# Kernel tuning notes

Measured on AMD Instinct MI355X. Metric: run time of the kernel, lower is better.

Reference implementation:

```python
import math
import jax, jax.numpy as jnp
from jax import lax

D_MODEL = 1024
BATCH = 8
SEQ = 8192
DEPTH = 2

GRID_W = 64
CTX_LEN = 256
N_MIXERS = 2
N_RWKV = (DEPTH + N_MIXERS - 1) // N_MIXERS
N_MLA = DEPTH // N_MIXERS
NORM_EPS = 1e-6
RWKV_HEAD = 64
RWKV_HEADS = D_MODEL // RWKV_HEAD
DECAY_LORA = 64
ICLR_LORA = 64
GN_EPS = 64e-5
N_DIR = 2
MLA_HEADS = 16
QK_NOPE = 64
QK_ROPE = 32
V_HEAD = 64
Q_LORA = 384
KV_LORA = 256
MLA_GATE = MLA_HEADS * V_HEAD
MLA_IN = Q_LORA + KV_LORA + QK_ROPE + MLA_GATE
ROPE_THETA = 10000.0
Q_BLOCK = 128


def rmsnorm(x, g, eps=NORM_EPS):
    xf = x.astype(jnp.float32)
    y = xf * lax.rsqrt(jnp.mean(xf * xf, axis=-1, keepdims=True) + eps)
    return (y * g.astype(jnp.float32)).astype(x.dtype)


def centred_shift(h):
    prev = jnp.pad(h[:, :-1], ((0, 0), (1, 0), (0, 0)))
    nxt = jnp.pad(h[:, 1:], ((0, 0), (0, 1), (0, 0)))
    return 0.5 * (prev + nxt) - h


def rwkv_prepare(h, mu, w_in, w0, w1, w2, a0, a1, a2, k_k, k_a):
    B, T, D = h.shape
    xx = centred_shift(h)
    lerp = lambda j: h + xx * mu[j]
    heads = lambda t: t.reshape(t.shape[:-1] + (RWKV_HEADS, RWKV_HEAD))
    r = heads(lerp(0) @ w_in[0])
    k = heads(lerp(1) @ w_in[1])
    v = heads(lerp(2) @ w_in[2])
    gate = lerp(3) @ w_in[3]
    xw, xa = lerp(4), lerp(5)
    wpre = w0[:, None, None, :] + jnp.einsum('nbtr,nrd->nbtd', jnp.tanh(jnp.einsum('btd,ndr->nbtr', xw, w1)), w2)
    wpre = wpre.astype(jnp.float32)
    logw = heads(-jnp.exp(-jax.nn.softplus(-wpre) - 0.5))
    a = heads(jax.nn.sigmoid(a0[:, None, None, :] + jnp.einsum('nbtr,nrd->nbtd', jnp.einsum('btd,ndr->nbtr', xa, a1), a2)))
    kkf = (k * k_k.reshape(RWKV_HEADS, RWKV_HEAD)).astype(jnp.float32)
    kk = (kkf / jnp.maximum(jnp.linalg.norm(kkf, axis=-1, keepdims=True), 1e-12)).astype(h.dtype)
    k_dir = k[None] * (1.0 + (a - 1.0) * k_a.reshape(RWKV_HEADS, RWKV_HEAD))
    b = kk[None] * a
    return r, logw, k_dir, v, -kk, b, gate


def orient_shared(t):
    return jnp.stack([t, jnp.flip(t, 1)])


def orient_dir(t):
    return jnp.stack([t[0], jnp.flip(t[1], 1)])


def wkv_scan(r, logw, k, v, a, b, s0):
    tm = lambda t: jnp.moveaxis(t.astype(jnp.float32), 2, 0)

    def step(s, inp):
        r_t, lw_t, k_t, v_t, a_t, b_t = inp
        sa = jnp.einsum('dbhij,dbhj->dbhi', s, a_t)
        s = s * jnp.exp(lw_t)[..., None, :] + sa[..., None] * b_t[..., None, :] + v_t[..., None] * k_t[..., None, :]
        return s, jnp.einsum('dbhij,dbhj->dbhi', s, r_t)

    s_fin, y = lax.scan(step, s0, (tm(r), tm(logw), tm(k), tm(v), tm(a), tm(b)))
    return jnp.moveaxis(y, 0, 2), s_fin


def rwkv_run(prep, s0):
    r, logw, k_dir, v, a_vec, b, gate = prep
    return wkv_scan(orient_shared(r), orient_dir(logw), orient_dir(k_dir), orient_shared(v),
                    orient_shared(a_vec), orient_dir(b), s0)


def rwkv_readout(y, prep, r_k, lnx_g, lnx_b, w_out):
    r, logw, k_dir, v, a_vec, b, gate = prep
    B, T, D = gate.shape
    yf = y[0] + jnp.flip(y[1], 1)
    mean = jnp.mean(yf, axis=-1, keepdims=True)
    var = jnp.mean(jnp.square(yf - mean), axis=-1, keepdims=True)
    yn = ((yf - mean) * lax.rsqrt(var + GN_EPS)).reshape(B, T, D).astype(gate.dtype) * lnx_g + lnx_b
    bonus = jnp.sum(r[None] * k_dir * r_k, axis=(0, -1))[..., None] * v
    o = (yn + bonus.reshape(B, T, D)) * jax.nn.silu(gate)
    return o @ w_out


def rwkv_mixer(h_x, h_c, mu, w_in, w0, w1, w2, a0, a1, a2, k_k, k_a, r_k, lnx_g, lnx_b, w_out, need_ctx):
    B = h_x.shape[0]
    p_c = rwkv_prepare(h_c, mu, w_in, w0, w1, w2, a0, a1, a2, k_k, k_a)
    p_x = rwkv_prepare(h_x, mu, w_in, w0, w1, w2, a0, a1, a2, k_k, k_a)
    s0 = jnp.zeros((N_DIR, B, RWKV_HEADS, RWKV_HEAD, RWKV_HEAD), jnp.float32)
    y_c, s_c = rwkv_run(p_c, s0)
    y_x, _ = rwkv_run(p_x, s_c)
    d_x = rwkv_readout(y_x, p_x, r_k, lnx_g, lnx_b, w_out)
    d_c = rwkv_readout(y_c, p_c, r_k, lnx_g, lnx_b, w_out) if need_ctx else None
    return d_x, d_c


def axial_rope_angles(T, rows):
    row = jnp.broadcast_to(jnp.arange(rows)[:, None], (rows, GRID_W)).reshape(T).astype(jnp.float32)
    col = jnp.broadcast_to(jnp.arange(GRID_W)[None, :], (rows, GRID_W)).reshape(T).astype(jnp.float32)
    n_axis = QK_ROPE // 2
    inv = 1.0 / (ROPE_THETA ** (jnp.arange(0, n_axis, 2, dtype=jnp.float32) / n_axis))
    ang = jnp.concatenate([row[:, None] * inv, col[:, None] * inv], axis=-1)
    return jnp.cos(ang), jnp.sin(ang)


def apply_rope(x, cos, sin):
    half = QK_ROPE // 2
    x1, x2 = x[..., :half], x[..., half:]
    c = cos[:, None, :].astype(x.dtype)
    s = sin[:, None, :].astype(x.dtype)
    return jnp.concatenate([x1 * c - x2 * s, x1 * s + x2 * c], axis=-1)


def mla_project(h, w_in, q_norm_g, w_qb, kv_norm_g, w_kvb, cos=None, sin=None):
    B, T, D = h.shape
    p = h @ w_in
    q_c, kv_c, k_pe, gate = jnp.split(p, [Q_LORA, Q_LORA + KV_LORA, Q_LORA + KV_LORA + QK_ROPE], axis=-1)
    q = (rmsnorm(q_c, q_norm_g) @ w_qb).reshape(B, T, MLA_HEADS, QK_NOPE + QK_ROPE)
    kv = (rmsnorm(kv_c, kv_norm_g) @ w_kvb).reshape(B, T, MLA_HEADS, QK_NOPE + V_HEAD)
    q_nope, q_pe = q[..., :QK_NOPE], q[..., QK_NOPE:]
    k_nope, v = kv[..., :QK_NOPE], kv[..., QK_NOPE:]
    k_pe = k_pe[:, :, None, :]
    if cos is not None:
        q_pe = apply_rope(q_pe, cos, sin)
        k_pe = apply_rope(k_pe, cos, sin)
    q = jnp.concatenate([q_nope, q_pe], axis=-1)
    k = jnp.concatenate([k_nope, jnp.broadcast_to(k_pe, (B, T, MLA_HEADS, QK_ROPE))], axis=-1)
    return q, k, v, gate


def attend(q, k, v):
    s = jnp.einsum('bqhd,bkhd->bhqk', q, k, preferred_element_type=jnp.float32) * (1.0 / math.sqrt(QK_NOPE + QK_ROPE))
    p = jax.nn.softmax(s, axis=-1).astype(v.dtype)
    return jnp.einsum('bhqk,bkhd->bqhd', p, v, preferred_element_type=jnp.float32).astype(q.dtype)


def mla_mixer(h_x, h_c, cos, sin, w_in, q_norm_g, w_qb, kv_norm_g, w_kvb, w_out, need_ctx):
    B, T, D = h_x.shape
    L = h_c.shape[1]
    q_x, k_x, v_x, g_x = mla_project(h_x, w_in, q_norm_g, w_qb, kv_norm_g, w_kvb, cos, sin)
    q_c, k_c, v_c, g_c = mla_project(h_c, w_in, q_norm_g, w_qb, kv_norm_g, w_kvb)
    k_all = jnp.concatenate([k_x, k_c], axis=1)
    v_all = jnp.concatenate([v_x, v_c], axis=1)
    qb = q_x.reshape(B, T // Q_BLOCK, Q_BLOCK, MLA_HEADS, QK_NOPE + QK_ROPE).swapaxes(0, 1)
    o = lax.map(lambda qblk: attend(qblk, k_all, v_all), qb)
    o = o.swapaxes(0, 1).reshape(B, T, MLA_GATE)
    d_x = (o * jax.nn.silu(g_x)) @ w_out
    d_c = None
    if need_ctx:
        o_c = attend(q_c, k_c, v_c).reshape(B, L, MLA_GATE)
        d_c = (o_c * jax.nn.silu(g_c)) @ w_out
    return d_x, d_c


def setup_inputs(seed: int = 0) -> dict:
    key = jax.random.key(seed)
    ks = iter(jax.random.split(key, 40))
    nrm = lambda shape, scale: scale * jax.random.normal(next(ks), shape, jnp.float32)
    D, NR, NM = D_MODEL, N_RWKV, N_MLA
    return {
        'x': nrm((BATCH, SEQ, D), 1.0),
        'c': nrm((BATCH, D), 1.0),
        'ctx': nrm((BATCH, CTX_LEN, D), 1.0),
        'c_ctx': nrm((D,), 1.0),
        'norm_g': 1.0 + nrm((DEPTH, D), 0.05),
        'mod_w': nrm((DEPTH, D, 3 * D), 0.5 * D ** -0.5),
        'mod_b': nrm((DEPTH, 3 * D), 0.05),
        'rwkv_mu': jax.random.uniform(next(ks), (NR, 6, D), jnp.float32),
        'rwkv_w_in': nrm((NR, 4, D, D), D ** -0.5),
        'rwkv_w0': jax.random.uniform(next(ks), (NR, N_DIR, D), jnp.float32, -6.0, -1.0),
        'rwkv_w1': nrm((NR, N_DIR, D, DECAY_LORA), D ** -0.5),
        'rwkv_w2': nrm((NR, N_DIR, DECAY_LORA, D), 0.5 * DECAY_LORA ** -0.5),
        'rwkv_a0': nrm((NR, N_DIR, D), 0.1),
        'rwkv_a1': nrm((NR, N_DIR, D, ICLR_LORA), D ** -0.5),
        'rwkv_a2': nrm((NR, N_DIR, ICLR_LORA, D), 0.5 * ICLR_LORA ** -0.5),
        'rwkv_k_k': 0.85 + nrm((NR, D), 0.05),
        'rwkv_k_a': 1.0 + nrm((NR, D), 0.05),
        'rwkv_r_k': nrm((NR, RWKV_HEADS, RWKV_HEAD), 0.1),
        'rwkv_lnx_g': 1.0 + nrm((NR, D), 0.05),
        'rwkv_lnx_b': nrm((NR, D), 0.02),
        'rwkv_w_out': nrm((NR, D, D), D ** -0.5),
        'mla_w_in': nrm((NM, D, MLA_IN), D ** -0.5),
        'mla_q_norm_g': 1.0 + nrm((NM, Q_LORA), 0.05),
        'mla_w_qb': nrm((NM, Q_LORA, MLA_HEADS * (QK_NOPE + QK_ROPE)), Q_LORA ** -0.5),
        'mla_kv_norm_g': 1.0 + nrm((NM, KV_LORA), 0.05),
        'mla_w_kvb': nrm((NM, KV_LORA, MLA_HEADS * (QK_NOPE + V_HEAD)), KV_LORA ** -0.5),
        'mla_w_out': nrm((NM, MLA_GATE, D), MLA_GATE ** -0.5),
        'final_g': 1.0 + nrm((D,), 0.05),
    }


def reference(x, c, ctx, c_ctx, norm_g, mod_w, mod_b, rwkv_mu, rwkv_w_in, rwkv_w0, rwkv_w1, rwkv_w2,
              rwkv_a0, rwkv_a1, rwkv_a2, rwkv_k_k, rwkv_k_a, rwkv_r_k, rwkv_lnx_g, rwkv_lnx_b, rwkv_w_out,
              mla_w_in, mla_q_norm_g, mla_w_qb, mla_kv_norm_g, mla_w_kvb, mla_w_out, final_g):
    T = x.shape[1]
    ROWS = T // GRID_W
    cos, sin = axial_rope_angles(T, ROWS)
    for i in range(DEPTH):
        last = i == DEPTH - 1
        mod_x = jax.nn.silu(c) @ mod_w[i] + mod_b[i]
        mod_c = jax.nn.silu(c_ctx) @ mod_w[i] + mod_b[i]
        sh_x, sc_x, g_x = jnp.split(mod_x[:, None, :], 3, axis=-1)
        sh_c, sc_c, g_c = jnp.split(mod_c, 3, axis=-1)
        h_x = rmsnorm(x, norm_g[i]) * (1.0 + sc_x) + sh_x
        h_c = rmsnorm(ctx, norm_g[i]) * (1.0 + sc_c) + sh_c
        j = i // N_MIXERS
        if i % N_MIXERS == 0:
            d_x, d_c = rwkv_mixer(h_x, h_c, rwkv_mu[j], rwkv_w_in[j], rwkv_w0[j], rwkv_w1[j], rwkv_w2[j],
                                  rwkv_a0[j], rwkv_a1[j], rwkv_a2[j], rwkv_k_k[j], rwkv_k_a[j], rwkv_r_k[j],
                                  rwkv_lnx_g[j], rwkv_lnx_b[j], rwkv_w_out[j], not last)
        else:
            d_x, d_c = mla_mixer(h_x, h_c, cos, sin, mla_w_in[j], mla_q_norm_g[j], mla_w_qb[j],
                                 mla_kv_norm_g[j], mla_w_kvb[j], mla_w_out[j], not last)
        x = x + g_x * d_x
        if not last:
            ctx = ctx + g_c * d_c
    return rmsnorm(x, final_g)
```

## Files before the change

### kernel.hip

```cpp
#include <hip/hip_runtime.h>
#include <hip/hip_cooperative_groups.h>
#include <cstdio>
#include <cstdint>
namespace cg = cooperative_groups;

typedef unsigned short bf16_t;
typedef short bf16x8 __attribute__((ext_vector_type(8)));
typedef short s16x4 __attribute__((ext_vector_type(4)));
typedef float f32x16 __attribute__((ext_vector_type(16)));
typedef float f32x4 __attribute__((ext_vector_type(4)));
typedef float f32x2 __attribute__((ext_vector_type(2)));
typedef unsigned u32x4 __attribute__((ext_vector_type(4)));
typedef unsigned u32x2 __attribute__((ext_vector_type(2)));

constexpr int D = 1024, NB = 8, T = 8192, L = 256, TL = T + L, NTOK = NB * TL;
constexpr int NTHR = 512;

constexpr size_t U = (size_t)NTOK * 1024 * 2;
constexpr size_t OFF_H = 0, OFF_R = U, OFF_K = 2 * U, OFF_V = 3 * U, OFF_G = 4 * U, OFF_Y0 = 5 * U, OFF_Y1 = 6 * U;
constexpr size_t OFF_LORA = 7 * U;
constexpr size_t OFF_BONUS = OFF_LORA + (size_t)NTOK * 256 * 2;
constexpr size_t OFF_WIN0 = OFF_BONUS + (size_t)2 * NTOK * 16 * 4;
constexpr size_t OFF_WOUT0 = OFF_WIN0 + (size_t)4352 * 1024 * 2;
constexpr size_t OFF_WIN1 = OFF_WOUT0 + (size_t)1024 * 1024 * 2;
// ... 403 lines not shown
  float mu[4][16];
#pragma unroll
  for (int j = 0; j < 4; ++j)
#pragma unroll
    for (int i = 0; i < 4; ++i) {
      const f32x4 m4 = *(const f32x4*)(p.in[7] + j * 1024 + i * 256 + lane * 4);
      mu[j][4 * i] = m4[0]; mu[j][4 * i + 1] = m4[1]; mu[j][4 * i + 2] = m4[2]; mu[j][4 * i + 3] = m4[3];
    }
  float hp[16], hc[16], hn[16];
  RowX xa, xb, xc;
  if (r0 > 0) { ld_row(p, r0 - 1, lane, xc); }
  ld_row(p, r0, lane, xa);
  if (r0 + 1 < NTOK) ld_row(p, r0 + 1, lane, xb);
  if (r0 > 0) fin_row(mod, g4, lane, xc, hp);
  else {
#pragma unroll
    for (int e = 0; e < 16; ++e) hp[e] = 0.f;
  }
  fin_row(mod, g4, lane, xa, hc);
  xa = xb;
  if (r0 + 2 < NTOK) ld_row(p, r0 + 2, lane, xb);
  for (int n = r0; n < r1; ++n) {
    const int t = n % TL;
    if (n + 3 < NTOK) ld_row(p, n + 3, lane, xc);
    if (n + 1 < NTOK) fin_row(mod, g4, lane, xa, hn);
    else {
#pragma unroll
      for (int e = 0; e < 16; ++e) hn[e] = 0.f;
    }
    const float fp = (t != 0 && t != T) ? 0.5f : 0.f, fn = (t != T - 1 && t != TL - 1) ? 0.5f : 0.f;
#pragma unroll
    for (int i = 0; i < 4; ++i) st_bf16x4_nt(H + (size_t)n * 1024 + i * 256 + lane * 4, hc[4 * i], hc[4 * i + 1], hc[4 * i + 2], hc[4 * i + 3]);
#pragma unroll
    for (int j = 0; j < 4; ++j) {
      bf16_t* dst = lerp_base(p, j, n) + (size_t)n * 1024 + lane * 4;
#pragma unroll
      for (int i = 0; i < 4; ++i) {
        float o[4];
#pragma unroll
        for (int e = 0; e < 4; ++e) { const float c = hc[4 * i + e]; o[e] = c + (fp * hp[4 * i + e] + fn * hn[4 * i + e] - c) * mu[j][4 * i + e]; }
        st_bf16x4_nt(dst + i * 256, o[0], o[1], o[2], o[3]);
      }
    }
#pragma unroll
    for (int e = 0; e < 16; ++e) { hp[e] = hc[e]; hc[e] = hn[e]; }
    xa = xb; xb = xc;
  }
}

__device__ void phase_final(float* out, const float* fg) {
  const int lane = threadIdx.x & 63, gw = blockIdx.x * 8 + (threadIdx.x >> 6), nw = gridDim.x * 8;
  f32x4 g4[4];
#pragma unroll
  for (int i = 0; i < 4; ++i) g4[i] = *(const f32x4*)(fg + i * 256 + lane * 4);
  f32x4 va[4], vb[4];
  if (gw < NB * T) {
#pragma unroll
    for (int i = 0; i < 4; ++i) va[i] = *(const f32x4*)(out + (size_t)gw * D + i * 256 + lane * 4); }
  for (int n = gw; n < NB * T; n += nw) {
    if (n + nw < NB * T) {
#pragma unroll
      for (int i = 0; i < 4; ++i) vb[i] = *(const f32x4*)(out + (size_t)(n + nw) * D + i * 256 + lane * 4); }
    float ss = 0.f;
#pragma unroll
    for (int i = 0; i < 4; ++i) ss += va[i][0] * va[i][0] + va[i][1] * va[i][1] + va[i][2] * va[i][2] + va[i][3] * va[i][3];
    ss = wave_sum(ss);
    const float rstd = rsqrtf(ss * (1.f / 1024.f) + 1e-6f);
#pragma unroll
    for (int i = 0; i < 4; ++i) {
      f32x4 o;
#pragma unroll
      for (int e = 0; e < 4; ++e) o[e] = va[i][e] * rstd * g4[i][e];
      *(f32x4*)(out + (size_t)n * D + i * 256 + lane * 4) = o;
    }
#pragma unroll
    for (int i = 0; i < 4; ++i) va[i] = vb[i];
  }
}

__device__ __forceinline__ int scan_row(int g, int d, int b) {
  if (g < L) { const int tt = d ? (L - 1 - g) : g; return b * TL + T + tt; }
  g -= L; const int tt = d ? (T - 1 - g) : g; return b * TL + tt;
}
constexpr int SC_WD = 0, SC_AR = 8192, SC_BK = SC_AR + 33 * 256, SC_VV = SC_BK + 32768, SC_BUF = SC_VV + 8192;
constexpr int SC_IC = 2 * SC_BUF, SC_YB = SC_IC + 8192, SC_DUMP = SC_YB + 2 * 33 * 256, SC_END = SC_DUMP + 256;
#define MFMA16(a, b, c) __builtin_amdgcn_mfma_f32_16x16x32_bf16((a), (b), (c), 0, 0, 0)
struct ScCoef { u32x4 a0, a1; u32x4 k0, k1, k2, k3; float vi; };
__device__ __forceinline__ ScCoef sc_ld(const char* buf, int t, int arOff, int wOff, int bkOff, int vOff) {
  ScCoef c;
  const char* ar = buf + SC_AR + t * 256 + arOff;
  c.a0 = *(const u32x4*)(ar); c.a1 = *(const u32x4*)(ar + 64);
  const char* bk = buf + SC_BK + t * 1024 + bkOff;
  c.k0 = *(const u32x4*)(bk); c.k1 = *(const u32x4*)(bk + 256); c.k2 = *(const u32x4*)(bk + 512); c.k3 = *(const u32x4*)(bk + 768);
  c.vi = *(const float*)(buf + SC_VV + t * 256 + vOff);
  return c;
}
__device__ void phase_scan(const Params& p, char* lds) {
  unsigned char* ws = p.ws;
  const int tid = threadIdx.x, lane = tid & 63, wid = __builtin_amdgcn_readfirstlane(tid >> 6), r32 = lane & 31, hi = lane >> 5;
  const bf16_t* Rg = (const bf16_t*)(ws + OFF_R); const bf16_t* Kg = (const bf16_t*)(ws + OFF_K); const bf16_t* Vg = (const bf16_t*)(ws + OFF_V);
  const bf16_t* Lg = (const bf16_t*)(ws + OFF_LORA);
  constexpr int NCH = TL / 32;
  for (int sidx = blockIdx.x; sidx < 256; sidx += gridDim.x) {
    const int d = sidx >> 7, b = (sidx >> 4) & 7, h = sidx & 15;
    bf16_t* Yg = (bf16_t*)(ws + (d ? OFF_Y1 : OFF_Y0));
    if (wid < 4) {
      const int cw = wid, c16 = lane & 15, q = lane >> 4;
      const int arOff = (c16 & 1) * 128 + q * 16, wOff = q * 16, bkOff = c16 * 16, vOff = (cw * 16 + c16) * 4;
      f32x4 St0 = {0.f, 0.f, 0.f, 0.f}, St1 = St0, St2 = St0, St3 = St0;
      __syncthreads();
      __syncthreads();
      for (int c = 0; c < NCH; ++c) {
        const char* buf = lds + (c & 1) * SC_BUF;
        char* yb = (q == 0) ? (lds + SC_YB + (c & 1) * (33 * 256) + (cw * 16 + c16) * 4) : (lds + SC_DUMP + lane * 4);
        const int ystride = (q == 0) ? 256 : 0;
        ScCoef cur = sc_ld(buf, 0, arOff, wOff, bkOff, vOff);
#pragma unroll 1
        for (int half = 0; half < 2; ++half) {
#pragma unroll 4
          for (int tt = 0; tt < 16; ++tt) {
            const int t = half * 16 + tt;
            const ScCoef nxt = sc_ld(buf, t + 1, arOff, wOff, bkOff, vOff);
            u32x4 b1 = {cvtpk(St0[0], St0[1]), cvtpk(St0[2], St0[3]), cvtpk(St1[0], St1[1]), cvtpk(St1[2], St1[3])};
            u32x4 b2 = {cvtpk(St2[0], St2[1]), cvtpk(St2[2], St2[3]), cvtpk(St3[0], St3[1]), cvtpk(St3[2], St3[3])};
            f32x4 out = {0.f, 0.f, 0.f, 0.f};
            out = MFMA16(*(bf16x8*)&cur.a0, *(bf16x8*)&b1, out);
            out = MFMA16(*(bf16x8*)&cur.a1, *(bf16x8*)&b2, out);
            u32x4 bu = {q == 0 ? cvtpk(out[0], cur.vi) : 0u, 0u, 0u, 0u};
            St0 = MFMA16(*(bf16x8*)&cur.k0, *(bf16x8*)&bu, St0);
            St1 = MFMA16(*(bf16x8*)&cur.k1, *(bf16x8*)&bu, St1);
            St2 = MFMA16(*(bf16x8*)&cur.k2, *(bf16x8*)&bu, St2);
            St3 = MFMA16(*(bf16x8*)&cur.k3, *(bf16x8*)&bu, St3);
            *(float*)(yb + t * ystride) = out[1];
            cur = nxt;
          }
          if (half == 1) {
            u32x4 b1 = {cvtpk(St0[0], St0[1]), cvtpk(St0[2], St0[3]), cvtpk(St1[0], St1[1]), cvtpk(St1[2], St1[3])};
            u32x4 b2 = {cvtpk(St2[0], St2[1]), cvtpk(St2[2], St2[3]), cvtpk(St3[0], St3[1]), cvtpk(St3[2], St3[3])};
            f32x4 out = {0.f, 0.f, 0.f, 0.f};
            out = MFMA16(*(bf16x8*)&cur.a0, *(bf16x8*)&b1, out);
            out = MFMA16(*(bf16x8*)&cur.a1, *(bf16x8*)&b2, out);
            *(float*)(yb + 32 * ystride) = out[1];
            const char* pw = buf + SC_WD + 31 * 256 + wOff;
            St0 *= *(const f32x4*)(pw); St1 *= *(const f32x4*)(pw + 64); St2 *= *(const f32x4*)(pw + 128); St3 *= *(const f32x4*)(pw + 192);
          }
          __syncthreads();
        }
      }
    } else {
      const int pw = wid - 4, ptid = tid - 256;
      const int pstep = ptid >> 3, j0 = (ptid & 7) * 8;
      const int apos0 = (j0 >> 5) * 32 + (((j0 & 31) & 15) >> 2) * 8 + 4 * ((j0 & 31) >> 4), apos1 = apos0 + 8;
      float* Bg = (float*)(ws + OFF_BONUS) + (size_t)d * NTOK * 16;
      float kkc[8], kac[8], rkc[8];
#pragma unroll
      for (int e = 0; e < 8; ++e) { kkc[e] = p.in[15][h * 64 + j0 + e]; kac[e] = p.in[16][h * 64 + j0 + e]; rkc[e] = p.in[17][h * 64 + j0 + e]; }
      const int mat = pw >> 1, jh = pw & 1;
      bf16x8 w2f[4]; float bias;
      {
        const float* W2 = (mat ? p.in[14] : p.in[11]) + (size_t)d * 64 * 1024;
#pragma unroll
        for (int ks = 0; ks < 4; ++ks) {
          u32x4 w;
#pragma unroll
          for (int qq = 0; qq < 4; ++qq) {
            const int r0 = ks * 16 + 8 * hi + 2 * qq;
            w[qq] = cvtpk(W2[(size_t)r0 * 1024 + h * 64 + jh * 32 + r32], W2[(size_t)(r0 + 1) * 1024 + h * 64 + jh * 32 + r32]);
          }
          w2f[ks] = *(bf16x8*)&w;
        }
        bias = (mat ? p.in[12] : p.in[9])[d * 1024 + h * 64 + jh * 32 + r32];
      }
      u32x4 pR, pK, pV; bf16x8 pl[4];
      float kk[8], kr[8], rr[8];
      float* IC = (float*)(lds + SC_IC);
      auto prefetch = [&](int c) {
        const size_t row = (size_t)scan_row(c * 32 + pstep, d, b) * 1024 + h * 64 + j0;
        pR = *(const u32x4*)(Rg + row); pK = *(const u32x4*)(Kg + row); pV = *(const u32x4*)(Vg + row);
        const size_t lrow = (size_t)scan_row(c * 32 + r32, d, b);
#pragma unroll
        for (int ks = 0; ks < 4; ++ks) pl[ks] = *(const bf16x8*)(Lg + lrow * 256 + mat * 128 + d * 64 + ks * 16 + hi * 8);
      };
      auto stageA = [&](int c) {
        char* buf = lds + (c & 1) * SC_BUF;
        float* Wd = (float*)(buf + SC_WD); float* Vv = (float*)(buf + SC_VV); bf16_t* AR = (bf16_t*)(buf + SC_AR);
        f32x16 acc;
#pragma unroll
        for (int r = 0; r < 16; ++r) acc[r] = 0.f;
#pragma unroll
        for (int ks = 0; ks < 4; ++ks) acc = MFMA(pl[ks], w2f[ks], acc);
        if (mat == 0) {
          float c[16];
#pragma unroll
          for (int r = 0; r < 16; ++r) c[r] = -0.6065306597126334f * __builtin_amdgcn_rcpf(1.f + __expf(-(acc[r] + bias)));
#pragma unroll
          for (int g = 0; g < 4; ++g) { c[4 * g + 1] += c[4 * g]; c[4 * g + 2] += c[4 * g + 1]; c[4 * g + 3] += c[4 * g + 2]; }
          float run = 0.f;
#pragma unroll
          for (int g = 0; g < 4; ++g) {
            const float own = c[4 * g + 3];
            auto rr2 = __builtin_amdgcn_permlane32_swap(__float_as_uint(own), __float_as_uint(own), false, false);
            const float both = __uint_as_float(rr2[0]) + __uint_as_float(rr2[1]), partner = both - own;
            const float off = hi ? run + partner : run;
#pragma unroll
            for (int e = 0; e < 4; ++e) Wd[crow(4 * g + e, hi) * 64 + jh * 32 + r32] = __expf(off + c[4 * g + e]);
            run += both;
          }
        } else {
#pragma unroll
          for (int r = 0; r < 16; ++r) IC[crow(r, hi) * 64 + jh * 32 + r32] = __builtin_amdgcn_rcpf(1.f + __expf(-(acc[r] + bias)));
        }
        float ss = 0.f;
#pragma unroll
        for (int w = 0; w < 4; ++w) {
          rr[2 * w] = lo16(pR[w]); rr[2 * w + 1] = hi16(pR[w]);
          kr[2 * w] = lo16(pK[w]); kr[2 * w + 1] = hi16(pK[w]);
        }
        f32x4 v0 = {lo16(pV[0]), hi16(pV[0]), lo16(pV[1]), hi16(pV[1])}, v1 = {lo16(pV[2]), hi16(pV[2]), lo16(pV[3]), hi16(pV[3])};
        *(f32x4*)(Vv + pstep * 64 + j0) = v0; *(f32x4*)(Vv + pstep * 64 + j0 + 4) = v1;
#pragma unroll
        for (int e = 0; e < 8; ++e) { kk[e] = kr[e] * kkc[e]; ss += kk[e] * kk[e]; }
        ss = red8(ss);
        const float inv = rsqrtf(fmaxf(ss, 1e-24f));
#pragma unroll
        for (int e = 0; e < 8; ++e) kk[e] *= inv;
      };
      auto stageB = [&](int c) {
        char* buf = lds + (c & 1) * SC_BUF;
        u32x4* BK = (u32x4*)(buf + SC_BK); bf16_t* AR = (bf16_t*)(buf + SC_AR);
        const f32x4 i0 = *(const f32x4*)(IC + pstep * 64 + j0), i1 = *(const f32x4*)(IC + pstep * 64 + j0 + 4);
        const float ic[8] = {i0[0], i0[1], i0[2], i0[3], i1[0], i1[1], i1[2], i1[3]};
        const float* Pt = (const float*)(buf + SC_WD) + pstep * 64 + j0;
        const f32x4 pt0 = *(const f32x4*)(Pt), pt1 = *(const f32x4*)(Pt + 4);
        f32x4 pm0 = {1.f, 1.f, 1.f, 1.f}, pm1 = pm0;
        if (pstep > 0) { pm0 = *(const f32x4*)(Pt - 64); pm1 = *(const f32x4*)(Pt - 60); }
        const float pt[8] = {pt0[0], pt0[1], pt0[2], pt0[3], pt1[0], pt1[1], pt1[2], pt1[3]};
        const float pm[8] = {pm0[0], pm0[1], pm0[2], pm0[3], pm1[0], pm1[1], pm1[2], pm1[3]};
        { u32x2 lo = {cvtpk(-kk[0] * pm[0], -kk[1] * pm[1]), cvtpk(-kk[2] * pm[2], -kk[3] * pm[3])}, hi2 = {cvtpk(-kk[4] * pm[4], -kk[5] * pm[5]), cvtpk(-kk[6] * pm[6], -kk[7] * pm[7])};
          *(u32x2*)(AR + pstep * 128 + apos0) = lo; *(u32x2*)(AR + pstep * 128 + apos1) = hi2; }
        { u32x2 lo = {cvtpk(rr[0] * pt[0], rr[1] * pt[1]), cvtpk(rr[2] * pt[2], rr[3] * pt[3])}, hi2 = {cvtpk(rr[4] * pt[4], rr[5] * pt[5]), cvtpk(rr[6] * pt[6], rr[7] * pt[7])};
          *(u32x2*)(AR + (pstep + 1) * 128 + 64 + apos0) = lo; *(u32x2*)(AR + (pstep + 1) * 128 + 64 + apos1) = hi2; }
        float bs = 0.f;
#pragma unroll
        for (int e = 0; e < 8; ++e) {
          const float kd = kr[e] * (1.f + (ic[e] - 1.f) * kac[e]);
          const float ip = __builtin_amdgcn_rcpf(pt[e]);
          u32x4 slot = {cvtpk(kk[e] * ic[e] * ip, kd * ip), 0u, 0u, 0u};
          BK[pstep * 64 + j0 + e] = slot;
          bs += rr[e] * kd * rkc[e];
        }
        bs = red8(bs);
        if ((ptid & 7) == 0) Bg[(size_t)scan_row(c * 32 + pstep, d, b) * 16 + h] = bs;
      };
      auto writeout = [&](int c) {
        const float* Yb = (const float*)(lds + SC_YB + (c & 1) * (33 * 256)) + (pstep + 1) * 64 + j0;
        const f32x4 y0 = *(const f32x4*)(Yb), y1 = *(const f32x4*)(Yb + 4);
        u32x4 w = {cvtpk(y0[0], y0[1]), cvtpk(y0[2], y0[3]), cvtpk(y1[0], y1[1]), cvtpk(y1[2], y1[3])};
        *(u32x4*)(Yg + (size_t)scan_row(c * 32 + pstep, d, b) * 1024 + h * 64 + j0) = w;
      };
      prefetch(0);
      stageA(0);
      __syncthreads();
      stageB(0);
      prefetch(1);
      __syncthreads();
      for (int c = 0; c < NCH; ++c) {
        if (c >= 1) writeout(c - 1);
        if (c + 1 < NCH) stageA(c + 1);
        __syncthreads();
        if (c + 1 < NCH) { stageB(c + 1); if (c + 2 < NCH) prefetch(c + 2); }
        __syncthreads();
      }
      writeout(NCH - 1);
    }
    __syncthreads();
  }
}

__device__ void phase_readout(const Params& p) {
  unsigned char* ws = p.ws;
  const bf16_t* Y0 = (const bf16_t*)(ws + OFF_Y0); const bf16_t* Y1 = (const bf16_t*)(ws + OFF_Y1); const bf16_t* Vg = (const bf16_t*)(ws + OFF_V);
  bf16_t* G = (bf16_t*)(ws + OFF_G);
  const float* B0 = (const float*)(ws + OFF_BONUS); const float* B1 = B0 + (size_t)NTOK * 16;
  const int lane = threadIdx.x & 63, gw = blockIdx.x * 8 + (threadIdx.x >> 6), nw = gridDim.x * 8;
  const int c0 = lane * 16, hd = lane >> 2;
  float lg[16], lb[16];
#pragma unroll
  for (int e = 0; e < 16; ++e) { lg[e] = p.in[18][c0 + e]; lb[e] = p.in[19][c0 + e]; }
  struct RowIn { u32x4 a[2], b[2], v[2], g[2]; float b0, b1; };
  auto ldr = [&](int n, RowIn& r) {
    const size_t o = (size_t)n * 1024 + c0;
#pragma unroll
    for (int q = 0; q < 2; ++q) { r.a[q] = *(const u32x4*)(Y0 + o + 8 * q); r.b[q] = *(const u32x4*)(Y1 + o + 8 * q); r.v[q] = *(const u32x4*)(Vg + o + 8 * q); r.g[q] = *(const u32x4*)(G + o + 8 * q); }
    r.b0 = B0[(size_t)n * 16 + hd]; r.b1 = B1[(size_t)n * 16 + hd];
  };
  RowIn cur, nxt;
  if (gw < NTOK) ldr(gw, cur);
  for (int n = gw; n < NTOK; n += nw) {
    if (n + nw < NTOK) ldr(n + nw, nxt);
    const size_t o = (size_t)n * 1024 + c0;
    float y[16], v[16], g[16];
#pragma unroll
    for (int q = 0; q < 2; ++q) {
#pragma unroll
      for (int w = 0; w < 4; ++w) {
        y[8 * q + 2 * w] = lo16(cur.a[q][w]) + lo16(cur.b[q][w]); y[8 * q + 2 * w + 1] = hi16(cur.a[q][w]) + hi16(cur.b[q][w]);
        v[8 * q + 2 * w] = lo16(cur.v[q][w]); v[8 * q + 2 * w + 1] = hi16(cur.v[q][w]);
        g[8 * q + 2 * w] = lo16(cur.g[q][w]); g[8 * q + 2 * w + 1] = hi16(cur.g[q][w]);
      }
    }
    float s = 0.f;
#pragma unroll
    for (int e = 0; e < 16; ++e) s += y[e];
    s += dpp_f(s, 0); s += dpp_f(s, 1);
    const float mean = s * (1.f / 64.f);
    float q2 = 0.f;
#pragma unroll
    for (int e = 0; e < 16; ++e) { const float dlt = y[e] - mean; q2 += dlt * dlt; }
    q2 += dpp_f(q2, 0); q2 += dpp_f(q2, 1);
    const float rs = rsqrtf(q2 * (1.f / 64.f) + 64e-5f);
    const float bonus = cur.b0 + cur.b1;
    float r[16];
#pragma unroll
    for (int e = 0; e < 16; ++e) {
      const float yn = (y[e] - mean) * rs * lg[e] + lb[e];
      r[e] = (yn + bonus * v[e]) * (g[e] * sigmoidf_(g[e]));
    }
    u32x4 w0 = {cvtpk(r[0], r[1]), cvtpk(r[2], r[3]), cvtpk(r[4], r[5]), cvtpk(r[6], r[7])};
    u32x4 w1 = {cvtpk(r[8], r[9]), cvtpk(r[10], r[11]), cvtpk(r[12], r[13]), cvtpk(r[14], r[15])};
    *(u32x4*)(G + o) = w0; *(u32x4*)(G + o + 8) = w1;
    cur = nxt;
  }
}

constexpr int AT_SHMV = 16384, AT_KROW = 208, AT_SHMK = 64 * AT_KROW;
constexpr int AT_KOFF = 2 * AT_SHMV, AT_WOFF = AT_KOFF + 2 * AT_SHMK;
#define SBAR() __builtin_amdgcn_sched_barrier(0)
__device__ __forceinline__ void at_partialSM(f32x16& p0, f32x16& p1, float& m_reg, float& alpha, bool force) {
  float pm = p0[0];
#pragma unroll
  for (int r = 1; r < 16; ++r) pm = fmaxf(pm, p0[r]);
#pragma unroll
  for (int r = 0; r < 16; ++r) pm = fmaxf(pm, p1[r]);
  { auto rr = __builtin_amdgcn_permlane32_swap(__float_as_uint(pm), __float_as_uint(pm), false, false);
    pm = fmaxf(__uint_as_float(rr[0]), __uint_as_float(rr[1])); }
  if (__builtin_expect(!force && __all(pm <= AT_THR * 1.4426950408889634f), 1)) { alpha = 1.f; }
  else {
    const float dlt = force ? pm : fmaxf(pm, 0.f);
    alpha = force ? 1.f : __builtin_amdgcn_exp2f(-dlt); m_reg += dlt;
#pragma unroll
    for (int r = 0; r < 16; ++r) { p0[r] -= dlt; p1[r] -= dlt; }
  }
#pragma unroll
// ... 307 lines not shown
```

Before: 7.806 ms.

## Block the RWKV scan into 4-step chunks with intra-block triangular corrections

The sequential scan warps now advance the state four timesteps per iteration instead of one. Producer warps precompute, with small MFMAs, the intra-block pairwise scalar coefficients (a·b and r·k dot products) into a new LDS region, so the four state updates can be applied as one rank-4 MFMA update plus scalar triangular corrections. This cuts the serial MFMA dependency chain per chunk roughly fourfold, at the cost of more LDS traffic, extra producer-side work and a restructured LDS layout. The producer's global prefetch is also moved into stageA to overlap better, and scan-side barriers drop from per-half to per-four-blocks.

```diff
diff --git a/kernel.hip b/kernel.hip
--- a/kernel.hip
+++ b/kernel.hip
@@ -509,18 +509,19 @@
   if (g < L) { const int tt = d ? (L - 1 - g) : g; return b * TL + T + tt; }
   g -= L; const int tt = d ? (T - 1 - g) : g; return b * TL + tt;
 }
-constexpr int SC_WD = 0, SC_AR = 8192, SC_BK = SC_AR + 33 * 256, SC_VV = SC_BK + 32768, SC_BUF = SC_VV + 8192;
-constexpr int SC_IC = 2 * SC_BUF, SC_YB = SC_IC + 8192, SC_DUMP = SC_YB + 2 * 33 * 256, SC_END = SC_DUMP + 256;
+constexpr int SC_P = 0, SC_ARA = 8192, SC_ARR = SC_ARA + 4096, SC_BK = SC_ARR + 4096, SC_SCAL = SC_BK + 8192, SC_VV = SC_SCAL + 1024, SC_BUF = SC_VV + 8192;
+constexpr int SC_IC = 2 * SC_BUF, SC_SCR = SC_IC + 8192, SC_YB = SC_SCR + 16384, SC_END = SC_YB + 2 * 8192;
 #define MFMA16(a, b, c) __builtin_amdgcn_mfma_f32_16x16x32_bf16((a), (b), (c), 0, 0, 0)
-struct ScCoef { u32x4 a0, a1; u32x4 k0, k1, k2, k3; float vi; };
-__device__ __forceinline__ ScCoef sc_ld(const char* buf, int t, int arOff, int wOff, int bkOff, int vOff) {
-  ScCoef c;
-  const char* ar = buf + SC_AR + t * 256 + arOff;
-  c.a0 = *(const u32x4*)(ar); c.a1 = *(const u32x4*)(ar + 64);
-  const char* bk = buf + SC_BK + t * 1024 + bkOff;
+struct ScBlk { u32x4 aa0, aa1, ar0, ar1, k0, k1, k2, k3; f32x4 v; f32x4 s[8]; };
+__device__ __forceinline__ void sc_ldb(ScBlk& c, const char* buf, int blk, int arOff, int bkOff, int vOff) {
+  const char* pa = buf + SC_ARA + blk * 512 + arOff; const char* pr = buf + SC_ARR + blk * 512 + arOff;
+  c.aa0 = *(const u32x4*)(pa); c.aa1 = *(const u32x4*)(pa + 64); c.ar0 = *(const u32x4*)(pr); c.ar1 = *(const u32x4*)(pr + 64);
+  const char* bk = buf + SC_BK + blk * 1024 + bkOff;
   c.k0 = *(const u32x4*)(bk); c.k1 = *(const u32x4*)(bk + 256); c.k2 = *(const u32x4*)(bk + 512); c.k3 = *(const u32x4*)(bk + 768);
-  c.vi = *(const float*)(buf + SC_VV + t * 256 + vOff);
-  return c;
+  c.v = *(const f32x4*)(buf + SC_VV + blk * 1024 + vOff);
+  const char* sp = buf + SC_SCAL + blk * 128;
+#pragma unroll
+  for (int i = 0; i < 8; ++i) c.s[i] = *(const f32x4*)(sp + i * 16);
 }
 __device__ void phase_scan(const Params& p, char* lds) {
   unsigned char* ws = p.ws;
@@ -533,50 +534,50 @@
     bf16_t* Yg = (bf16_t*)(ws + (d ? OFF_Y1 : OFF_Y0));
     if (wid < 4) {
       const int cw = wid, c16 = lane & 15, q = lane >> 4;
-      const int arOff = (c16 & 1) * 128 + q * 16, wOff = q * 16, bkOff = c16 * 16, vOff = (cw * 16 + c16) * 4;
+      const int arOff = (c16 & 3) * 128 + q * 16, wOff = q * 16, bkOff = c16 * 16, vOff = (cw * 16 + c16) * 16;
       f32x4 St0 = {0.f, 0.f, 0.f, 0.f}, St1 = St0, St2 = St0, St3 = St0;
-      __syncthreads();
-      __syncthreads();
+      __syncthreads(); __syncthreads();
       for (int c = 0; c < NCH; ++c) {
         const char* buf = lds + (c & 1) * SC_BUF;
-        char* yb = (q == 0) ? (lds + SC_YB + (c & 1) * (33 * 256) + (cw * 16 + c16) * 4) : (lds + SC_DUMP + lane * 4);
-        const int ystride = (q == 0) ? 256 : 0;
-        ScCoef cur = sc_ld(buf, 0, arOff, wOff, bkOff, vOff);
+        char* yb = lds + SC_YB + (c & 1) * 8192 + (cw * 16 + c16) * 16;
+        ScBlk cur; sc_ldb(cur, buf, 0, arOff, bkOff, vOff);
 #pragma unroll 1
-        for (int half = 0; half < 2; ++half) {
-#pragma unroll 4
-          for (int tt = 0; tt < 16; ++tt) {
-            const int t = half * 16 + tt;
-            const ScCoef nxt = sc_ld(buf, t + 1, arOff, wOff, bkOff, vOff);
-            u32x4 b1 = {cvtpk(St0[0], St0[1]), cvtpk(St0[2], St0[3]), cvtpk(St1[0], St1[1]), cvtpk(St1[2], St1[3])};
-            u32x4 b2 = {cvtpk(St2[0], St2[1]), cvtpk(St2[2], St2[3]), cvtpk(St3[0], St3[1]), cvtpk(St3[2], St3[3])};
-            f32x4 out = {0.f, 0.f, 0.f, 0.f};
-            out = MFMA16(*(bf16x8*)&cur.a0, *(bf16x8*)&b1, out);
-            out = MFMA16(*(bf16x8*)&cur.a1, *(bf16x8*)&b2, out);
-            u32x4 bu = {q == 0 ? cvtpk(out[0], cur.vi) : 0u, 0u, 0u, 0u};
-            St0 = MFMA16(*(bf16x8*)&cur.k0, *(bf16x8*)&bu, St0);
-            St1 = MFMA16(*(bf16x8*)&cur.k1, *(bf16x8*)&bu, St1);
-            St2 = MFMA16(*(bf16x8*)&cur.k2, *(bf16x8*)&bu, St2);
-            St3 = MFMA16(*(bf16x8*)&cur.k3, *(bf16x8*)&bu, St3);
-            *(float*)(yb + t * ystride) = out[1];
-            cur = nxt;
-          }
-          if (half == 1) {
-            u32x4 b1 = {cvtpk(St0[0], St0[1]), cvtpk(St0[2], St0[3]), cvtpk(St1[0], St1[1]), cvtpk(St1[2], St1[3])};
-            u32x4 b2 = {cvtpk(St2[0], St2[1]), cvtpk(St2[2], St2[3]), cvtpk(St3[0], St3[1]), cvtpk(St3[2], St3[3])};
-            f32x4 out = {0.f, 0.f, 0.f, 0.f};
-            out = MFMA16(*(bf16x8*)&cur.a0, *(bf16x8*)&b1, out);
-            out = MFMA16(*(bf16x8*)&cur.a1, *(bf16x8*)&b2, out);
-            *(float*)(yb + 32 * ystride) = out[1];
-            const char* pw = buf + SC_WD + 31 * 256 + wOff;
+        for (int blk = 0; blk < 8; ++blk) {
+          ScBlk nxt; sc_ldb(nxt, buf, (blk + 1) & 7, arOff, bkOff, vOff);
+          u32x4 b1 = {cvtpk(St0[0], St0[1]), cvtpk(St0[2], St0[3]), cvtpk(St1[0], St1[1]), cvtpk(St1[2], St1[3])};
+          u32x4 b2 = {cvtpk(St2[0], St2[1]), cvtpk(St2[2], St2[3]), cvtpk(St3[0], St3[1]), cvtpk(St3[2], St3[3])};
+          f32x4 sr = {0.f, 0.f, 0.f, 0.f}, yr = sr;
+          sr = MFMA16(*(bf16x8*)&cur.aa0, *(bf16x8*)&b1, sr); yr = MFMA16(*(bf16x8*)&cur.ar0, *(bf16x8*)&b1, yr);
+          sr = MFMA16(*(bf16x8*)&cur.aa1, *(bf16x8*)&b2, sr); yr = MFMA16(*(bf16x8*)&cur.ar1, *(bf16x8*)&b2, yr);
+          const float v1 = cur.v[0], v2 = cur.v[1], v3 = cur.v[2], v4 = cur.v[3];
+          const f32x4 s0 = cur.s[0], s1 = cur.s[1], s2 = cur.s[2], s3 = cur.s[3], s4 = cur.s[4], s5 = cur.s[5], s6 = cur.s[6], s7 = cur.s[7];
+          const float sa1 = sr[0];
+          const float sa2 = sr[1] + s0[0] * sa1 + s1[2] * v1;
+          const float sa3 = sr[2] + s0[1] * sa1 + s1[3] * v1 + s0[2] * sa2 + s2[0] * v2;
+          const float sa4 = sr[3] + s0[3] * sa1 + s2[1] * v1 + s1[0] * sa2 + s2[2] * v2 + s1[1] * sa3 + s2[3] * v3;
+          f32x4 y;
+          y[0] = yr[0] + s3[0] * sa1 + s5[2] * v1;
+          y[1] = yr[1] + s3[1] * sa1 + s5[3] * v1 + s3[2] * sa2 + s6[0] * v2;
+          y[2] = yr[2] + s3[3] * sa1 + s6[1] * v1 + s4[0] * sa2 + s6[2] * v2 + s4[1] * sa3 + s6[3] * v3;
+          y[3] = yr[3] + s4[2] * sa1 + s7[0] * v1 + s4[3] * sa2 + s7[1] * v2 + s5[0] * sa3 + s7[2] * v3 + s5[1] * sa4 + s7[3] * v4;
+          u32x4 bu = {cvtpk(sa1, v1), cvtpk(sa2, v2), cvtpk(sa3, v3), cvtpk(sa4, v4)};
+          if (q != 0) { bu[0] = 0u; bu[1] = 0u; bu[2] = 0u; bu[3] = 0u; }
+          St0 = MFMA16(*(bf16x8*)&cur.k0, *(bf16x8*)&bu, St0);
+          St1 = MFMA16(*(bf16x8*)&cur.k1, *(bf16x8*)&bu, St1);
+          St2 = MFMA16(*(bf16x8*)&cur.k2, *(bf16x8*)&bu, St2);
+          St3 = MFMA16(*(bf16x8*)&cur.k3, *(bf16x8*)&bu, St3);
+          *(f32x4*)(yb + blk * 1024) = y;
+          cur = nxt;
+          if (blk == 7) {
+            const char* pw = buf + SC_P + 31 * 256 + wOff;
             St0 *= *(const f32x4*)(pw); St1 *= *(const f32x4*)(pw + 64); St2 *= *(const f32x4*)(pw + 128); St3 *= *(const f32x4*)(pw + 192);
           }
-          __syncthreads();
+          if (blk == 3 || blk == 7) __syncthreads();
         }
       }
     } else {
       const int pw = wid - 4, ptid = tid - 256;
-      const int pstep = ptid >> 3, j0 = (ptid & 7) * 8;
+      const int pstep = ptid >> 3, j0 = (ptid & 7) * 8, pblk = pstep >> 2, psb = pstep & 3;
       const int apos0 = (j0 >> 5) * 32 + (((j0 & 31) & 15) >> 2) * 8 + 4 * ((j0 & 31) >> 4), apos1 = apos0 + 8;
       float* Bg = (float*)(ws + OFF_BONUS) + (size_t)d * NTOK * 16;
       float kkc[8], kac[8], rkc[8];
@@ -601,6 +602,7 @@
       u32x4 pR, pK, pV; bf16x8 pl[4];
       float kk[8], kr[8], rr[8];
       float* IC = (float*)(lds + SC_IC);
+      bf16_t* SCR = (bf16_t*)(lds + SC_SCR);
       auto prefetch = [&](int c) {
         const size_t row = (size_t)scan_row(c * 32 + pstep, d, b) * 1024 + h * 64 + j0;
         pR = *(const u32x4*)(Rg + row); pK = *(const u32x4*)(Kg + row); pV = *(const u32x4*)(Vg + row);
@@ -610,27 +612,27 @@
       };
       auto stageA = [&](int c) {
         char* buf = lds + (c & 1) * SC_BUF;
-        float* Wd = (float*)(buf + SC_WD); float* Vv = (float*)(buf + SC_VV); bf16_t* AR = (bf16_t*)(buf + SC_AR);
+        float* Pd = (float*)(buf + SC_P); float* VV = (float*)(buf + SC_VV);
         f32x16 acc;
 #pragma unroll
         for (int r = 0; r < 16; ++r) acc[r] = 0.f;
 #pragma unroll
         for (int ks = 0; ks < 4; ++ks) acc = MFMA(pl[ks], w2f[ks], acc);
         if (mat == 0) {
-          float c[16];
-#pragma unroll
-          for (int r = 0; r < 16; ++r) c[r] = -0.6065306597126334f * __builtin_amdgcn_rcpf(1.f + __expf(-(acc[r] + bias)));
-#pragma unroll
-          for (int g = 0; g < 4; ++g) { c[4 * g + 1] += c[4 * g]; c[4 * g + 2] += c[4 * g + 1]; c[4 * g + 3] += c[4 * g + 2]; }
+          float cc[16];
+#pragma unroll
+          for (int r = 0; r < 16; ++r) cc[r] = -0.6065306597126334f * __builtin_amdgcn_rcpf(1.f + __expf(-(acc[r] + bias)));
+#pragma unroll
+          for (int g = 0; g < 4; ++g) { cc[4 * g + 1] += cc[4 * g]; cc[4 * g + 2] += cc[4 * g + 1]; cc[4 * g + 3] += cc[4 * g + 2]; }
           float run = 0.f;
 #pragma unroll
           for (int g = 0; g < 4; ++g) {
-            const float own = c[4 * g + 3];
+            const float own = cc[4 * g + 3];
             auto rr2 = __builtin_amdgcn_permlane32_swap(__float_as_uint(own), __float_as_uint(own), false, false);
             const float both = __uint_as_float(rr2[0]) + __uint_as_float(rr2[1]), partner = both - own;
             const float off = hi ? run + partner : run;
 #pragma unroll
-            for (int e = 0; e < 4; ++e) Wd[crow(4 * g + e, hi) * 64 + jh * 32 + r32] = __expf(off + c[4 * g + e]);
+            for (int e = 0; e < 4; ++e) Pd[crow(4 * g + e, hi) * 64 + jh * 32 + r32] = __expf(off + cc[4 * g + e]);
             run += both;
           }
         } else {
@@ -643,8 +645,10 @@
           rr[2 * w] = lo16(pR[w]); rr[2 * w + 1] = hi16(pR[w]);
           kr[2 * w] = lo16(pK[w]); kr[2 * w + 1] = hi16(pK[w]);
         }
-        f32x4 v0 = {lo16(pV[0]), hi16(pV[0]), lo16(pV[1]), hi16(pV[1])}, v1 = {lo16(pV[2]), hi16(pV[2]), lo16(pV[3]), hi16(pV[3])};
-        *(f32x4*)(Vv + pstep * 64 + j0) = v0; *(f32x4*)(Vv + pstep * 64 + j0 + 4) = v1;
+        const float vv[8] = {lo16(pV[0]), hi16(pV[0]), lo16(pV[1]), hi16(pV[1]), lo16(pV[2]), hi16(pV[2]), lo16(pV[3]), hi16(pV[3])};
+        if (c + 1 < NCH) prefetch(c + 1);
+#pragma unroll
+        for (int e = 0; e < 8; ++e) VV[(pblk * 64 + j0 + e) * 4 + psb] = vv[e];
 #pragma unroll
         for (int e = 0; e < 8; ++e) { kk[e] = kr[e] * kkc[e]; ss += kk[e] * kk[e]; }
         ss = red8(ss);
@@ -654,48 +658,71 @@
       };
       auto stageB = [&](int c) {
         char* buf = lds + (c & 1) * SC_BUF;
-        u32x4* BK = (u32x4*)(buf + SC_BK); bf16_t* AR = (bf16_t*)(buf + SC_AR);
         const f32x4 i0 = *(const f32x4*)(IC + pstep * 64 + j0), i1 = *(const f32x4*)(IC + pstep * 64 + j0 + 4);
         const float ic[8] = {i0[0], i0[1], i0[2], i0[3], i1[0], i1[1], i1[2], i1[3]};
-        const float* Pt = (const float*)(buf + SC_WD) + pstep * 64 + j0;
+        const float* Pt = (const float*)(buf + SC_P) + pstep * 64 + j0;
         const f32x4 pt0 = *(const f32x4*)(Pt), pt1 = *(const f32x4*)(Pt + 4);
         f32x4 pm0 = {1.f, 1.f, 1.f, 1.f}, pm1 = pm0;
         if (pstep > 0) { pm0 = *(const f32x4*)(Pt - 64); pm1 = *(const f32x4*)(Pt - 60); }
         const float pt[8] = {pt0[0], pt0[1], pt0[2], pt0[3], pt1[0], pt1[1], pt1[2], pt1[3]};
         const float pm[8] = {pm0[0], pm0[1], pm0[2], pm0[3], pm1[0], pm1[1], pm1[2], pm1[3]};
-        { u32x2 lo = {cvtpk(-kk[0] * pm[0], -kk[1] * pm[1]), cvtpk(-kk[2] * pm[2], -kk[3] * pm[3])}, hi2 = {cvtpk(-kk[4] * pm[4], -kk[5] * pm[5]), cvtpk(-kk[6] * pm[6], -kk[7] * pm[7])};
-          *(u32x2*)(AR + pstep * 128 + apos0) = lo; *(u32x2*)(AR + pstep * 128 + apos1) = hi2; }
-        { u32x2 lo = {cvtpk(rr[0] * pt[0], rr[1] * pt[1]), cvtpk(rr[2] * pt[2], rr[3] * pt[3])}, hi2 = {cvtpk(rr[4] * pt[4], rr[5] * pt[5]), cvtpk(rr[6] * pt[6], rr[7] * pt[7])};
-          *(u32x2*)(AR + (pstep + 1) * 128 + 64 + apos0) = lo; *(u32x2*)(AR + (pstep + 1) * 128 + 64 + apos1) = hi2; }
+        const u32x4 an = {cvtpk(-kk[0] * pm[0], -kk[1] * pm[1]), cvtpk(-kk[2] * pm[2], -kk[3] * pm[3]), cvtpk(-kk[4] * pm[4], -kk[5] * pm[5]), cvtpk(-kk[6] * pm[6], -kk[7] * pm[7])};
+        const u32x4 rn = {cvtpk(rr[0] * pt[0], rr[1] * pt[1]), cvtpk(rr[2] * pt[2], rr[3] * pt[3]), cvtpk(rr[4] * pt[4], rr[5] * pt[5]), cvtpk(rr[6] * pt[6], rr[7] * pt[7])};
+        bf16_t* ARa = (bf16_t*)(buf + SC_ARA) + (pblk * 4 + psb) * 64; bf16_t* ARr = (bf16_t*)(buf + SC_ARR) + (pblk * 4 + psb) * 64;
+        { u32x2 lo = {an[0], an[1]}, hi2 = {an[2], an[3]}; *(u32x2*)(ARa + apos0) = lo; *(u32x2*)(ARa + apos1) = hi2; }
+        { u32x2 lo = {rn[0], rn[1]}, hi2 = {rn[2], rn[3]}; *(u32x2*)(ARr + apos0) = lo; *(u32x2*)(ARr + apos1) = hi2; }
+        *(u32x4*)(SCR + (pstep * 4 + 0) * 64 + j0) = an; *(u32x4*)(SCR + (pstep * 4 + 1) * 64 + j0) = rn;
         float bs = 0.f;
+        unsigned bq[8], kq[8];
+        unsigned* BK = (unsigned*)(buf + SC_BK) + (pblk * 64 + j0) * 4 + psb;
 #pragma unroll
         for (int e = 0; e < 8; ++e) {
           const float kd = kr[e] * (1.f + (ic[e] - 1.f) * kac[e]);
           const float ip = __builtin_amdgcn_rcpf(pt[e]);
-          u32x4 slot = {cvtpk(kk[e] * ic[e] * ip, kd * ip), 0u, 0u, 0u};
-          BK[pstep * 64 + j0 + e] = slot;
+          const unsigned pr2 = cvtpk(kk[e] * ic[e] * ip, kd * ip);
+          BK[e * 4] = pr2;
+          bq[e] = pr2 & 0xffffu; kq[e] = pr2 >> 16;
           bs += rr[e] * kd * rkc[e];
         }
+        const u32x4 bn = {bq[0] | (bq[1] << 16), bq[2] | (bq[3] << 16), bq[4] | (bq[5] << 16), bq[6] | (bq[7] << 16)};
+        const u32x4 kn = {kq[0] | (kq[1] << 16), kq[2] | (kq[3] << 16), kq[4] | (kq[5] << 16), kq[6] | (kq[7] << 16)};
+        *(u32x4*)(SCR + (pstep * 4 + 2) * 64 + j0) = bn; *(u32x4*)(SCR + (pstep * 4 + 3) * 64 + j0) = kn;
         bs = red8(bs);
         if ((ptid & 7) == 0) Bg[(size_t)scan_row(c * 32 + pstep, d, b) * 16 + h] = bs;
       };
+      auto stageC = [&](int c) {
+        char* buf = lds + (c & 1) * SC_BUF;
+        asm volatile("s_waitcnt lgkmcnt(0)" ::: "memory");
+        const int n16 = lane & 15, q4 = lane >> 4;
+        const int stepA = (2 * pw + (n16 >> 3)) * 4 + (n16 & 3);
+        const bf16_t* Xr = SCR + (stepA * 4 + 2 + ((n16 >> 2) & 1)) * 64 + q4 * 8;
+        const bf16_t* Yc = SCR + (stepA * 4 + ((n16 >> 2) & 1)) * 64 + q4 * 8;
+        f32x4 g = {0.f, 0.f, 0.f, 0.f};
+        g = MFMA16(*(const bf16x8*)(Xr), *(const bf16x8*)(Yc), g);
+        g = MFMA16(*(const bf16x8*)(Xr + 32), *(const bf16x8*)(Yc + 32), g);
+        const int ctype = (n16 >> 2) & 1, t0 = n16 & 3, rtype = q4 & 1;
+        const int grp = ctype * 2 + rtype, base = grp == 0 ? 0 : (grp == 1 ? 6 : (grp == 2 ? 12 : 22));
+        float* sc = (float*)(buf + SC_SCAL) + (2 * pw + (n16 >> 3)) * 32 + base + (ctype ? (t0 + 1) * t0 / 2 : t0 * (t0 - 1) / 2);
+        if ((q4 >> 1) == (n16 >> 3)) {
+#pragma unroll
+          for (int e = 0; e < 4; ++e) if (ctype ? (e <= t0) : (e < t0)) sc[e] = g[e];
+        }
+      };
       auto writeout = [&](int c) {
-        const float* Yb = (const float*)(lds + SC_YB + (c & 1) * (33 * 256)) + (pstep + 1) * 64 + j0;
-        const f32x4 y0 = *(const f32x4*)(Yb), y1 = *(const f32x4*)(Yb + 4);
-        u32x4 w = {cvtpk(y0[0], y0[1]), cvtpk(y0[2], y0[3]), cvtpk(y1[0], y1[1]), cvtpk(y1[2], y1[3])};
+        const float* Yb = (const float*)(lds + SC_YB + (c & 1) * 8192) + (pblk * 64 + j0) * 4 + psb;
+        u32x4 w = {cvtpk(Yb[0], Yb[4]), cvtpk(Yb[8], Yb[12]), cvtpk(Yb[16], Yb[20]), cvtpk(Yb[24], Yb[28])};
         *(u32x4*)(Yg + (size_t)scan_row(c * 32 + pstep, d, b) * 1024 + h * 64 + j0) = w;
       };
       prefetch(0);
       stageA(0);
       __syncthreads();
-      stageB(0);
-      prefetch(1);
+      stageB(0); stageC(0);
       __syncthreads();
       for (int c = 0; c < NCH; ++c) {
         if (c >= 1) writeout(c - 1);
         if (c + 1 < NCH) stageA(c + 1);
         __syncthreads();
-        if (c + 1 < NCH) { stageB(c + 1); if (c + 2 < NCH) prefetch(c + 2); }
+        if (c + 1 < NCH) { stageB(c + 1); stageC(c + 1); }
         __syncthreads();
       }
       writeout(NCH - 1);
```

New measurement: 7.721 ms. No clear change (-1.1%).
